# Kernel tuning notes

Hardware: AMD Instinct MI355X
Metric: run time of the kernel (lower is better)

The kernel has to match this reference:

```python
import math
import jax, jax.numpy as jnp
from jax import lax


D_MODEL = 2048
BATCH = 4
SEQ = 4096
DEPTH = 4

GRID_W = 64
CTX_LEN = 256
BRANCH_WIDTH = D_MODEL // 2
N_BRANCH = 3
A_DH = 64
A_DV = 2 * A_DH
A_HEADS = BRANCH_WIDTH // A_DV
A_QK_WIDTH = A_HEADS * 2 * A_DH
A_SCALE = A_DH ** -0.5
A_Q_BLOCK = 128
ROPE_THETA = 10000.0
ROPE_PAIRS = A_DH // 4
LAMBDA_STD = 0.1
B_CHUNK = 128
B_GROUPS = 8
B_GDIM = BRANCH_WIDTH // B_GROUPS
C_WINDOWS = (2, 4, 8, 16)
C_GROUPS = len(C_WINDOWS)
C_GDIM = BRANCH_WIDTH // C_GROUPS
FFN_HIDDEN = ((8 * D_MODEL + 3 * 256 - 1) // (3 * 256)) * 256
ALPHA = (2 * DEPTH) ** 0.25
BETA = (8 * DEPTH) ** -0.25
LN_EPS = 1e-6
Q_OFF = 0
K_OFF = Q_OFF + A_QK_WIDTH
V_OFF = K_OFF + A_QK_WIDTH
V_END = V_OFF + BRANCH_WIDTH
BU_OFF = V_END
C_OFF = BU_OFF + 2 * BRANCH_WIDTH
G_OFF = C_OFF + BRANCH_WIDTH
IN_WIDTH = G_OFF + N_BRANCH * D_MODEL


f32 = jnp.float32


def norm_only(x):
    xf = x.astype(f32)
    mu = jnp.mean(xf, -1, keepdims=True)
    var = jnp.mean(jnp.square(xf - mu), -1, keepdims=True)
    return ((xf - mu) * lax.rsqrt(var + LN_EPS)).astype(x.dtype)


def layer_norm(x, g, b):
    xf = x.astype(f32)
    mu = jnp.mean(xf, -1, keepdims=True)
    var = jnp.mean(jnp.square(xf - mu), -1, keepdims=True)
    return ((xf - mu) * lax.rsqrt(var + LN_EPS) * g + b).astype(x.dtype)


def rms_norm(x, g):
    xf = x.astype(f32)
    return (xf * lax.rsqrt(jnp.mean(jnp.square(xf), -1, keepdims=True) + LN_EPS) * g).astype(x.dtype)


def adaln(cond, w, b, n_chunks):
    width = n_chunks * D_MODEL
    return jax.nn.silu(cond) @ w[:, :width] + b[:width]


def axial_rope_tables(row, col):
    inv = ROPE_THETA ** (-jnp.arange(ROPE_PAIRS, dtype=f32) / ROPE_PAIRS)
    ang = jnp.stack([row.astype(f32)[:, None] * inv, col.astype(f32)[:, None] * inv], axis=1)
    return jnp.cos(ang), jnp.sin(ang)


def apply_rope(x, cos, sin):
    xr = x.reshape(x.shape[:-1] + (2, 2, ROPE_PAIRS)).astype(f32)
    x1, x2 = xr[..., 0, :], xr[..., 1, :]
    cb, sb = cos[:, None, None], sin[:, None, None]
    out = jnp.stack([x1 * cb - x2 * sb, x1 * sb + x2 * cb], axis=-2)
    return out.reshape(x.shape).astype(x.dtype)


def heads_qk(z):
    return z.reshape(z.shape[0], z.shape[1], A_HEADS, 2, A_DH)


def heads_v(z):
    return z.reshape(z.shape[0], z.shape[1], A_HEADS, A_DV)


def diff_attention(q, k, v, lam):
    s = jnp.einsum('bqhmd,bkhmd->bhmqk', q, k).astype(f32) * A_SCALE
    p = jax.nn.softmax(s, axis=-1)
    a = (p[:, :, 0] - lam * p[:, :, 1]).astype(v.dtype)
    return jnp.einsum('bhqk,bkhd->bqhd', a, v)


def latent_diff_attention(q, k, v, lam):
    bsz, n, h, m, d = q.shape
    nblk = n // A_Q_BLOCK
    qb = jnp.moveaxis(q.reshape(bsz, nblk, A_Q_BLOCK, h, m, d), 1, 0)
    ob = lax.map(lambda blk: diff_attention(blk, k, v, lam), qb)
    return jnp.moveaxis(ob, 0, 1).reshape(bsz, n, h, v.shape[-1])


def diff_post(o, g, lam_init):
    o = rms_norm(o, g) * (1.0 - lam_init)
    return o.reshape(o.shape[0], o.shape[1], BRANCH_WIDTH)


def gmlp_branch(z_uv, ln_g, ln_b, w_s, b_s):
    z = jax.nn.gelu(z_uv, approximate=False)
    u, v = z[..., :BRANCH_WIDTH], z[..., BRANCH_WIDTH:]
    v = layer_norm(v, ln_g, ln_b)
    bsz, n, _ = v.shape
    v = v.reshape(bsz, n // B_CHUNK, B_CHUNK, B_GROUPS, B_GDIM)
    s = jnp.einsum('gij,bnjgc->bnigc', w_s, v) + b_s.T[:, :, None]
    return u * s.reshape(bsz, n, BRANCH_WIDTH)


def pool_branch(z, w_pool, scale):
    bsz, n, _ = z.shape
    zf = z.reshape(bsz, n, C_GROUPS, C_GDIM).astype(f32)
    cs = jnp.concatenate([jnp.zeros_like(zf[:, :1]), jnp.cumsum(zf, axis=1)], axis=1)
    t = jnp.arange(n)
    pooled = []
    for g, w in enumerate(C_WINDOWS):
        lo = jnp.clip(t - w // 2, 0, n)
        hi = jnp.clip(t - w // 2 + w, 0, n)
        cs_g = cs[:, :, g]
        pooled.append((cs_g[:, hi] - cs_g[:, lo]) / (hi - lo).astype(f32)[None, :, None])
    d = (jnp.stack(pooled, axis=2) - zf).astype(z.dtype)
    y = jnp.einsum('blgc,gcd->blgd', d, w_pool)
    return y.reshape(bsz, n, BRANCH_WIDTH) * scale


def merge_branches(z_gate, y_a, y_b, y_c, w_branch, w_out):
    bsz, n, _ = z_gate.shape
    ys = jnp.stack([y_a, y_b, y_c], axis=2)
    proj = jnp.einsum('blnw,nwd->blnd', ys, w_branch)
    gates = jax.nn.sigmoid(z_gate.reshape(bsz, n, N_BRANCH, D_MODEL))
    return jnp.sum(gates * proj, axis=2) @ w_out


def swiglu(h, w_gu, w_down):
    z = h @ w_gu
    return (jax.nn.silu(z[..., :FFN_HIDDEN]) * z[..., FFN_HIDDEN:]) @ w_down


def setup_inputs(seed: int = 0) -> dict:
    key = jax.random.key(seed)
    ks = jax.random.split(key, 24)

    def nrm(k, shape, scale):
        return jax.random.normal(k, shape, f32) * scale

    return {
        'x': nrm(ks[0], (BATCH, SEQ, D_MODEL), 1.0),
        'c': nrm(ks[1], (BATCH, D_MODEL), 1.0),
        'ctx': nrm(ks[2], (BATCH, CTX_LEN, D_MODEL), 1.0),
        'c_ctx': nrm(ks[3], (D_MODEL,), 1.0),
        'w_ada': nrm(ks[4], (DEPTH, D_MODEL, 6 * D_MODEL), 0.5 * D_MODEL ** -0.5),
        'b_ada': nrm(ks[5], (DEPTH, 6 * D_MODEL), 0.02),
        'w_in': nrm(ks[6], (DEPTH, D_MODEL, IN_WIDTH), D_MODEL ** -0.5),
        'lam_qk': nrm(ks[7], (DEPTH, 4, A_DH), LAMBDA_STD),
        'subln_g': 1.0 + nrm(ks[8], (DEPTH, A_DV), 0.1),
        'gmlp_ln_g': 1.0 + nrm(ks[9], (DEPTH, BRANCH_WIDTH), 0.1),
        'gmlp_ln_b': nrm(ks[10], (DEPTH, BRANCH_WIDTH), 0.02),
        'w_spatial': nrm(ks[11], (DEPTH, B_GROUPS, B_CHUNK, B_CHUNK), B_CHUNK ** -0.5),
        'b_spatial': 1.0 + nrm(ks[12], (DEPTH, B_GROUPS, B_CHUNK), 0.1),
        'w_pool': nrm(ks[13], (DEPTH, C_GROUPS, C_GDIM, C_GDIM), C_GDIM ** -0.5),
        'pool_scale': 1.0 + nrm(ks[14], (DEPTH, BRANCH_WIDTH), 0.1),
        'w_branch': nrm(ks[15], (DEPTH, N_BRANCH, BRANCH_WIDTH, D_MODEL), BRANCH_WIDTH ** -0.5),
        'w_out': nrm(ks[16], (DEPTH, D_MODEL, D_MODEL), BETA * D_MODEL ** -0.5),
        'ln1_g': 1.0 + nrm(ks[17], (DEPTH, D_MODEL), 0.1),
        'ln1_b': nrm(ks[18], (DEPTH, D_MODEL), 0.02),
        'w_gu': nrm(ks[19], (DEPTH, D_MODEL, 2 * FFN_HIDDEN), D_MODEL ** -0.5),
        'w_down': nrm(ks[20], (DEPTH, FFN_HIDDEN, D_MODEL), BETA * FFN_HIDDEN ** -0.5),
        'ln2_g': 1.0 + nrm(ks[21], (DEPTH, D_MODEL), 0.1),
        'ln2_b': nrm(ks[22], (DEPTH, D_MODEL), 0.02),
    }


def reference(x, c, ctx, c_ctx, w_ada, b_ada, w_in, lam_qk, subln_g, gmlp_ln_g, gmlp_ln_b,
              w_spatial, b_spatial, w_pool, pool_scale, w_branch, w_out, ln1_g, ln1_b,
              w_gu, w_down, ln2_g, ln2_b):
    n_lat = x.shape[1]
    rows = n_lat // GRID_W
    row = jnp.repeat(jnp.arange(rows), GRID_W)
    col = jnp.tile(jnp.arange(GRID_W), rows)
    cos, sin = axial_rope_tables(row, col)

    x = norm_only(x)
    ctx = norm_only(ctx)

    for l in range(DEPTH):
        last = l == DEPTH - 1
        lam_init = 0.8 - 0.6 * math.exp(-0.3 * l)
        lq = lam_qk[l].astype(f32)
        lam = jnp.exp(jnp.sum(lq[0] * lq[1])) - jnp.exp(jnp.sum(lq[2] * lq[3])) + lam_init

        sh_m, sc_m, g_m, sh_f, sc_f, g_f = jnp.split(adaln(c, w_ada[l], b_ada[l], 6)[:, None, :], 6, axis=-1)
        n_ctx_mod = 2 if last else 6
        mods_c = jnp.split(adaln(c_ctx, w_ada[l], b_ada[l], n_ctx_mod), n_ctx_mod, axis=-1)

        h = x * (1.0 + sc_m) + sh_m
        hc = ctx * (1.0 + mods_c[1]) + mods_c[0]
        z = h @ w_in[l]
        if last:
            zc_kv = hc @ w_in[l][:, K_OFF:V_END]
        else:
            zc = hc @ w_in[l]
            zc_kv = zc[..., K_OFF:V_END]
        k_c = heads_qk(zc_kv[..., :A_QK_WIDTH])
        v_c = heads_v(zc_kv[..., A_QK_WIDTH:])

        q = apply_rope(heads_qk(z[..., Q_OFF:K_OFF]), cos, sin)
        k = apply_rope(heads_qk(z[..., K_OFF:V_OFF]), cos, sin)
        v = heads_v(z[..., V_OFF:V_END])
        k_all = jnp.concatenate([k_c, k], axis=1)
        v_all = jnp.concatenate([v_c, v], axis=1)
        y_a = diff_post(latent_diff_attention(q, k_all, v_all, lam), subln_g[l], lam_init)
        y_b = gmlp_branch(z[..., BU_OFF:C_OFF], gmlp_ln_g[l], gmlp_ln_b[l], w_spatial[l], b_spatial[l])
        y_c = pool_branch(z[..., C_OFF:G_OFF], w_pool[l], pool_scale[l])
        out = merge_branches(z[..., G_OFF:], y_a, y_b, y_c, w_branch[l], w_out[l])
        x = layer_norm(ALPHA * x + g_m * out, ln1_g[l], ln1_b[l])

        hf = x * (1.0 + sc_f) + sh_f
        x = layer_norm(ALPHA * x + g_f * swiglu(hf, w_gu[l], w_down[l]), ln2_g[l], ln2_b[l])

        if not last:
            _, _, g_mc, sh_fc, sc_fc, g_fc = mods_c
            q_c = heads_qk(zc[..., Q_OFF:K_OFF])
            y_ac = diff_post(diff_attention(q_c, k_c, v_c, lam), subln_g[l], lam_init)
            y_bc = gmlp_branch(zc[..., BU_OFF:C_OFF], gmlp_ln_g[l], gmlp_ln_b[l], w_spatial[l], b_spatial[l])
            y_cc = pool_branch(zc[..., C_OFF:G_OFF], w_pool[l], pool_scale[l])
            out_c = merge_branches(zc[..., G_OFF:], y_ac, y_bc, y_cc, w_branch[l], w_out[l])
            ctx = layer_norm(ALPHA * ctx + g_mc * out_c, ln1_g[l], ln1_b[l])
            hfc = ctx * (1.0 + sc_fc) + sh_fc
            ctx = layer_norm(ALPHA * ctx + g_fc * swiglu(hfc, w_gu[l], w_down[l]), ln2_g[l], ln2_b[l])

    return x
```

## Files before the change

### kernel.hip

```cpp
#include <hip/hip_runtime.h>
#include <cstdio>
#include <cstdint>
#include <cmath>
namespace pg8 {
#define PG8_LAS __attribute__((address_space(3)))
typedef unsigned short bf16_t;
typedef short bf16x8 __attribute__((ext_vector_type(8)));
typedef float f32x4 __attribute__((ext_vector_type(4)));
typedef unsigned u32x4 __attribute__((ext_vector_type(4)));
constexpr int BM = 256, BK = 64, HALF = 128, HTB = HALF * BK * 2  , STAGE_BYTES = 8 * HTB, NXCD = 8, WGM = 8;

__host__ __device__ __forceinline__ int lds_byte(int r, int c) { const int st = (r >> 4) * 2 + (c >> 5), rr = r & 15, cc = c & 31, ob = rr * 64 + cc * 2; return st * 1024 + (ob ^ (((ob >> 9) & 1) << 5)); }
__host__ __device__ __forceinline__ void stage_rc(int b, int& R, int& C) { const int st = b / 1024, sb = b % 1024, swz = sb ^ (((sb >> 9) & 1) << 5); R = (st >> 1) * 16 + swz / 64; C = (st & 1) * 32 + (swz % 64) / 2; }
__host__ __device__ __forceinline__ int perm32(int rho) { const int n = rho >> 4, i = rho & 15; return 8 * (i >> 2) + 4 * n + (i & 3); }

struct Unit { int pm, pn, ka; };
struct Gemm { const bf16_t* A; const bf16_t* Bt; int M, N, K, lda, ldb; };

struct StaticOrder {
    int nM, nN, nwg, G, c;
    __host__ __device__ void init(int M, int N, int G_, int c_) { nM = M / BM; nN = N / BM; nwg = nM * nN; G = G_; c = c_; }
    __host__ __device__ bool next(int i, Unit& u) const {
        const long L = (long)i * G + c; if (L >= nwg) return false;
        int wgid = (int)L; { const int q = nwg / NXCD, r = nwg % NXCD, xcd = wgid % NXCD, off = wgid / NXCD; wgid = (xcd < r ? xcd * (q + 1) : r * (q + 1) + (xcd - r) * q) + off; }
        const int nig = WGM * nN, gid = wgid / nig, fm = gid * WGM, gsz = (nM - fm) < WGM ? (nM - fm) : WGM;
        u.pm = fm + ((wgid % nig) % gsz); u.pn = (wgid % nig) / gsz; u.ka = 0; return true;
    }
    __device__ __forceinline__ void a_ready(const Unit&) const {}
    __device__ __forceinline__ void done(const Unit&) const {}
};

struct SplitOrder {
    int nsplit, klen, G, c, pm0, ntile;
    __host__ __device__ void init(int pm0_, int ntile_, int nsplit_, int klen_, int G_, int c_) { pm0 = pm0_; ntile = ntile_; nsplit = nsplit_; klen = klen_; G = G_; c = c_; }
    __host__ __device__ bool next(int i, Unit& u) const { const int L = i * G + c; if (L >= ntile * nsplit) return false; const int tt = L / nsplit; u.pm = pm0 + (tt & 3); u.pn = tt >> 2; u.ka = (L - tt * nsplit) * klen; return true; }
    __device__ __forceinline__ void a_ready(const Unit&) const {}
    __device__ __forceinline__ void done(const Unit&) const {}
};
__device__ __forceinline__ unsigned cvt_pk_bf16(float lo, float hi) { unsigned r; asm volatile("v_cvt_pk_bf16_f32 %0, %1, %2" : "=v"(r) : "v"(lo), "v"(hi)); return r; }
typedef float f32x2 __attribute__((ext_vector_type(2)));
__device__ __forceinline__ f32x2 gelu_pk(f32x2 v) {
    const f32x2 av = __builtin_elementwise_abs(v), d = av * 0.2316418882f + 1.0f;
    f32x2 t; t.x = __builtin_amdgcn_rcpf(d.x); t.y = __builtin_amdgcn_rcpf(d.y);
    f32x2 q = t * 0.5307027145f + (-0.7265760135f); q = q * t + 0.7107068705f; q = q * t + (-0.142248368f); q = q * t + 0.127414796f; q = q * t;
    const f32x2 s = (v * v) * (-0.72134752044f);
    f32x2 e; e.x = __builtin_amdgcn_exp2f(s.x); e.y = __builtin_amdgcn_exp2f(s.y);
    const f32x2 m = v * (q * e), r = v - m;
    f32x2 o; o.x = v.x < 0.f ? m.x : r.x; o.y = v.y < 0.f ? m.y : r.y; return o;
}

typedef unsigned u32x2 __attribute__((ext_vector_type(2)));
__device__ __forceinline__ float bf_lo(unsigned w) { return __uint_as_float(w << 16); }
__device__ __forceinline__ float bf_hi(unsigned w) { return __uint_as_float(w & 0xffff0000u); }
__device__ __forceinline__ void store8_bf16(bf16_t* p, const f32x4 v0, const f32x4 v1) {
    u32x4 w; w.x = cvt_pk_bf16(v0[0], v0[1]); w.y = cvt_pk_bf16(v0[2], v0[3]); w.z = cvt_pk_bf16(v1[0], v1[1]); w.w = cvt_pk_bf16(v1[2], v1[3]); *(u32x4*)p = w;
}
__device__ __forceinline__ float sigmoid_f(float x) { return __builtin_amdgcn_rcpf(1.0f + __builtin_amdgcn_exp2f(x * -1.4426950408889634f)); }

struct EpiInProj {
    static constexpr bool PERM = true, AFTER_DRAIN = false; static constexpr int KSEG = 0;
    bf16_t* Z; const float* rope; float qscale; int ldc; int nlat; bf16_t* Kb; bf16_t* Vb;
    __device__ __forceinline__ void kseg(f32x4 (&)[2][2][4][2], const Unit&, int, int, int, int, int) const {}
    __device__ __forceinline__ void operator()(const f32x4 (&acc)[2][2][4][2], const Unit& u, int wr, int wc, int fr, int fq) const {
        const int pn = u.pn; const int row0 = u.pm * BM + wr * 64 + fr; const int col0 = pn * BM + wc * 32 + 8 * fq;
        if (pn < 8) {
            const float sc = pn < 4 ? qscale : 1.0f;
#pragma unroll
            for (int ai = 0; ai < 2; ++ai)
#pragma unroll
                for (int m = 0; m < 4; ++m) {
                    const int row = row0 + ai * HALF + m * 16; const int t = row & 4095; const int pos = (wc & 1) ? (t & 63) : (t >> 6);
                    f32x4 cs0 = *(const f32x4*)(rope + (pos * 16 + 4 * fq) * 2), cs1 = *(const f32x4*)(rope + (pos * 16 + 4 * fq) * 2 + 4);
                    if (row >= nlat) { cs0 = (f32x4){1.f, 0.f, 1.f, 0.f}; cs1 = cs0; }
                    bf16_t* rowp = Z + (size_t)row * ldc + col0;
                    if (pn >= 4) { const int bb = row < nlat ? (row >> 12) : ((row - nlat) >> 8), key = row < nlat ? 256 + (row & 4095) : ((row - nlat) & 255);
                        rowp = Kb + ((size_t)(bb * 8 + 2 * (pn - 4)) * 4352 + key) * 128 + wc * 32 + 8 * fq; }
#pragma unroll
                    for (int bj = 0; bj < 2; ++bj) {
                        const f32x4 a = acc[ai][bj][m][0], b = acc[ai][bj][m][1];
                        f32x4 o0, o1;
                        o0[0] = (a[0] * cs0[0] - a[1] * cs0[1]) * sc; o0[1] = (a[0] * cs0[1] + a[1] * cs0[0]) * sc;
                        o0[2] = (a[2] * cs0[2] - a[3] * cs0[3]) * sc; o0[3] = (a[2] * cs0[3] + a[3] * cs0[2]) * sc;
                        o1[0] = (b[0] * cs1[0] - b[1] * cs1[1]) * sc; o1[1] = (b[0] * cs1[1] + b[1] * cs1[0]) * sc;
                        o1[2] = (b[2] * cs1[2] - b[3] * cs1[3]) * sc; o1[3] = (b[2] * cs1[3] + b[3] * cs1[2]) * sc;
                        store8_bf16(rowp + (pn >= 4 ? (size_t)bj * 4352 * 128 : (size_t)bj * HALF), o0, o1);
                    }
                }
        } else if (pn < 12) {
#pragma unroll
            for (int ai = 0; ai < 2; ++ai)
#pragma unroll
                for (int m = 0; m < 4; ++m) { const int row = row0 + ai * HALF + m * 16; const int bb = row < nlat ? (row >> 12) : ((row - nlat) >> 8), key = row < nlat ? 256 + (row & 4095) : ((row - nlat) & 255);
                    bf16_t* rowp = Vb + ((size_t)(bb * 8 + 2 * (pn - 8)) * 4352 + key) * 128 + wc * 32 + 8 * fq;
#pragma unroll
                    for (int bj = 0; bj < 2; ++bj) store8_bf16(rowp + (size_t)bj * 4352 * 128, acc[ai][bj][m][0], acc[ai][bj][m][1]); }
        } else if (pn >= 20 && pn < 24) {
#pragma unroll
            for (int ai = 0; ai < 2; ++ai)
#pragma unroll
                for (int m = 0; m < 4; ++m) { bf16_t* rowp = Z + (size_t)(row0 + ai * HALF + m * 16) * ldc + col0;
#pragma unroll
                    for (int bj = 0; bj < 2; ++bj) store8_bf16(rowp + bj * HALF, acc[ai][bj][m][0], acc[ai][bj][m][1]); }
        } else if (pn < 20) {
#pragma unroll
            for (int ai = 0; ai < 2; ++ai)
#pragma unroll
                for (int m = 0; m < 4; ++m) { bf16_t* rowp = Z + (size_t)(row0 + ai * HALF + m * 16) * ldc + col0;
#pragma unroll
                    for (int bj = 0; bj < 2; ++bj) { const f32x4 v0 = acc[ai][bj][m][0], v1 = acc[ai][bj][m][1];
                        const f32x2 a = gelu_pk((f32x2){v0[0], v0[1]}), b = gelu_pk((f32x2){v0[2], v0[3]}), c = gelu_pk((f32x2){v1[0], v1[1]}), d = gelu_pk((f32x2){v1[2], v1[3]});
                        store8_bf16(rowp + bj * HALF, (f32x4){a.x, a.y, b.x, b.y}, (f32x4){c.x, c.y, d.x, d.y}); } }
        } else {
#pragma unroll
            for (int ai = 0; ai < 2; ++ai)
#pragma unroll
                for (int m = 0; m < 4; ++m) { bf16_t* rowp = Z + (size_t)(row0 + ai * HALF + m * 16) * ldc + col0;
#pragma unroll
                    for (int bj = 0; bj < 2; ++bj) { const f32x4 v0 = acc[ai][bj][m][0], v1 = acc[ai][bj][m][1]; f32x4 o0, o1;
#pragma unroll
                        for (int i = 0; i < 4; ++i) { o0[i] = __builtin_fmaxf(sigmoid_f(v0[i]), 1e-12f); o1[i] = __builtin_fmaxf(sigmoid_f(v1[i]), 1e-12f); }
                        store8_bf16(rowp + bj * HALF, o0, o1); } }
        }
    }
};

struct EpiGate {
    static constexpr bool PERM = true, AFTER_DRAIN = false; static constexpr int KSEG = 16;
    const bf16_t* G; int ldg; bf16_t* O; int ldo;
    __device__ __forceinline__ void kseg(f32x4 (&acc)[2][2][4][2], const Unit& u, int seg, int wr, int wc, int fr, int fq) const {
        const int row0 = u.pm * BM + wr * 64 + fr; const int col0 = u.pn * BM + wc * 32 + 8 * fq;
#pragma unroll
        for (int ai = 0; ai < 2; ++ai)
#pragma unroll
            for (int m = 0; m < 4; ++m) { const bf16_t* gp = G + (size_t)(row0 + ai * HALF + m * 16) * ldg + (seg - 1) * 2048 + col0;
#pragma unroll
                for (int bj = 0; bj < 2; ++bj) { const u32x4 ga = *(const u32x4*)(gp + bj * HALF), gb = *(const u32x4*)(gp + 2048 + bj * HALF);
                    f32x4 r0, r1;
                    r0[0] = bf_lo(ga.x) * __builtin_amdgcn_rcpf(bf_lo(gb.x)); r0[1] = bf_hi(ga.x) * __builtin_amdgcn_rcpf(bf_hi(gb.x));
                    r0[2] = bf_lo(ga.y) * __builtin_amdgcn_rcpf(bf_lo(gb.y)); r0[3] = bf_hi(ga.y) * __builtin_amdgcn_rcpf(bf_hi(gb.y));
                    r1[0] = bf_lo(ga.z) * __builtin_amdgcn_rcpf(bf_lo(gb.z)); r1[1] = bf_hi(ga.z) * __builtin_amdgcn_rcpf(bf_hi(gb.z));
                    r1[2] = bf_lo(ga.w) * __builtin_amdgcn_rcpf(bf_lo(gb.w)); r1[3] = bf_hi(ga.w) * __builtin_amdgcn_rcpf(bf_hi(gb.w));
                    acc[ai][bj][m][0] *= r0; acc[ai][bj][m][1] *= r1; }
                asm volatile("" ::: "memory"); }
    }
    __device__ __forceinline__ void operator()(const f32x4 (&acc)[2][2][4][2], const Unit& u, int wr, int wc, int fr, int fq) const {
        const int row0 = u.pm * BM + wr * 64 + fr; const int col0 = u.pn * BM + wc * 32 + 8 * fq;
#pragma unroll
        for (int ai = 0; ai < 2; ++ai)
#pragma unroll
            for (int m = 0; m < 4; ++m) { const size_t row = (size_t)(row0 + ai * HALF + m * 16); const bf16_t* gp = G + row * ldg + 2 * 2048 + col0; bf16_t* op = O + row * ldo + col0;
#pragma unroll
                for (int bj = 0; bj < 2; ++bj) { const u32x4 g = *(const u32x4*)(gp + bj * HALF);
                    const f32x4 g0 = (f32x4){bf_lo(g.x), bf_hi(g.x), bf_lo(g.y), bf_hi(g.y)}, g1 = (f32x4){bf_lo(g.z), bf_hi(g.z), bf_lo(g.w), bf_hi(g.w)};
                    store8_bf16(op + bj * HALF, acc[ai][bj][m][0] * g0, acc[ai][bj][m][1] * g1); }
                asm volatile("" ::: "memory"); }
    }
};

template <bool SLAB> struct EpiResidT {
    static constexpr bool PERM = !SLAB, AFTER_DRAIN = false; static constexpr int KSEG = 0;
    const float* gv; int gstride; void* Tw; int ldc; int klen, nlat;
    __device__ __forceinline__ void kseg(f32x4 (&)[2][2][4][2], const Unit&, int, int, int, int, int) const {}
    __device__ __forceinline__ void operator()(const f32x4 (&acc)[2][2][4][2], const Unit& u, int wr, int wc, int fr, int fq) const {
        const int row0 = u.pm * BM + wr * 64 + fr; const int grp = u.pm < 64 ? (u.pm >> 4) : 4;
        if constexpr (SLAB) {
            const int col0 = u.pn * BM + wc * 32 + 4 * fq;
            f32x4 g[2][2];
#pragma unroll
            for (int bj = 0; bj < 2; ++bj)
#pragma unroll
                for (int n = 0; n < 2; ++n) g[bj][n] = *(const f32x4*)(gv + (size_t)grp * gstride + col0 + bj * HALF + n * 16);
#pragma unroll
            for (int ai = 0; ai < 2; ++ai)
#pragma unroll
                for (int m = 0; m < 4; ++m) { float* pp = (float*)Tw + ((size_t)(u.ka / klen) * 1024 + (size_t)(row0 + ai * HALF + m * 16 - nlat)) * ldc + col0;
#pragma unroll
                    for (int bj = 0; bj < 2; ++bj)
#pragma unroll
                        for (int n = 0; n < 2; ++n) *(f32x4*)(pp + bj * HALF + n * 16) = g[bj][n] * acc[ai][bj][m][n]; }
        } else {
            const int col0 = u.pn * BM + wc * 32 + 8 * fq;
            f32x4 g[2][2];
#pragma unroll
            for (int bj = 0; bj < 2; ++bj)
#pragma unroll
                for (int n = 0; n < 2; ++n) g[bj][n] = *(const f32x4*)(gv + (size_t)grp * gstride + col0 + bj * HALF + n * 4);
#pragma unroll
            for (int ai = 0; ai < 2; ++ai)
#pragma unroll
                for (int m = 0; m < 4; ++m) { bf16_t* tp = (bf16_t*)Tw + (size_t)(row0 + ai * HALF + m * 16) * ldc + col0;
#pragma unroll
                    for (int bj = 0; bj < 2; ++bj) store8_bf16(tp + bj * HALF, g[bj][0] * acc[ai][bj][m][0], g[bj][1] * acc[ai][bj][m][1]); }
        }
    }
};

struct EpiSwiglu {
    static constexpr bool PERM = true, AFTER_DRAIN = false; static constexpr int KSEG = 0;
    bf16_t* H; int ldc;
    __device__ __forceinline__ void kseg(f32x4 (&)[2][2][4][2], const Unit&, int, int, int, int, int) const {}
    __device__ __forceinline__ void operator()(const f32x4 (&acc)[2][2][4][2], const Unit& u, int wr, int wc, int fr, int fq) const {
        const int row0 = u.pm * BM + wr * 64 + fr, col0 = u.pn * HALF + wc * 32 + 8 * fq;
#pragma unroll
        for (int ai = 0; ai < 2; ++ai)
#pragma unroll
            for (int m = 0; m < 4; ++m) { bf16_t* rowp = H + (size_t)(row0 + ai * HALF + m * 16) * ldc + col0; f32x4 o[2];
#pragma unroll
                for (int n = 0; n < 2; ++n) { const f32x4 gt = acc[ai][0][m][n], up = acc[ai][1][m][n];
#pragma unroll
                    for (int i = 0; i < 4; ++i) o[n][i] = gt[i] * sigmoid_f(gt[i]) * up[i]; }
                store8_bf16(rowp, o[0], o[1]); }
    }
};
template <class Epi, class Sched, bool ALIGN_EPI = false, bool SP2 = false>
__device__ __forceinline__ void gemm_phase(PG8_LAS unsigned char* lds, const Gemm g, const Sched& S, const Epi& E) {
    int tid_ = threadIdx.x; asm volatile("" : "+v"(tid_));
    const int tid = tid_, wid = __builtin_amdgcn_readfirstlane(tid >> 6), lane = tid & 63, wr = wid >> 2, wc = wid & 3, fr = lane & 15, fq = lane >> 4;
    const int K = g.K, nt = K / BK;
    unsigned voffA[2], voffB[2];
#pragma unroll
    for (int i = 0; i < 2; ++i) { int R, C; stage_rc(tid * 16 + i * 8192, R, C); const int Rb = Epi::PERM ? ((R & ~31) + perm32(R & 31)) : R;
        voffA[i] = (unsigned)(R * g.lda + C) * 2u; voffB[i] = (unsigned)(Rb * g.ldb + C) * 2u; }
    const size_t kstep = (size_t)(BK * 2);
    const size_t hstepA = (size_t)HALF * g.lda * 2, hstepB = (size_t)HALF * g.ldb * 2;
    const size_t tstepA = 2 * hstepA, tstepB = 2 * hstepB;
    const unsigned ldsw = (unsigned)wid * 1024u;
    const int aoff = lds_byte(wr * 64 + fr, fq * 8), boff = lds_byte(wc * 32 + fr, fq * 8);
#define PG8_SA(b, h) (((b) * 2 + (h)) * HTB)
#define PG8_SB(b, h) ((4 + (b) * 2 + (h)) * HTB)
#define PG8_STAGE(bufoff, gbase, voff) do { _Pragma("unroll") for (int _i = 0; _i < 2; ++_i) \
        __builtin_amdgcn_global_load_lds((const unsigned*)((const char*)(gbase) + (voff)[_i]), (PG8_LAS unsigned*)(lds + (bufoff) + ldsw + _i * 8192), 16, 0, 0); } while (0)
#define PG8_LDA(dst, b, h) do { _Pragma("unroll") for (int m = 0; m < 4; ++m) _Pragma("unroll") for (int k = 0; k < 2; ++k) dst[m][k] = *(const PG8_LAS bf16x8*)(lds + PG8_SA(b, h) + aoff + m * 2048 + k * 1024); } while (0)
#define PG8_LDB(dst, b, h) do { _Pragma("unroll") for (int n = 0; n < 2; ++n) _Pragma("unroll") for (int k = 0; k < 2; ++k) dst[n][k] = *(const PG8_LAS bf16x8*)(lds + PG8_SB(b, h) + boff + n * 2048 + k * 1024); } while (0)
#define PG8_MMA(ai, bj, At, Bt) do { __builtin_amdgcn_s_setprio(1); _Pragma("unroll") for (int m = 0; m < 4; ++m) _Pragma("unroll") for (int n = 0; n < 2; ++n) _Pragma("unroll") for (int k = 0; k < 2; ++k) \
        acc[ai][bj][m][n] = __builtin_amdgcn_mfma_f32_16x16x32_bf16(Bt[n][k], At[m][k], acc[ai][bj][m][n], 0, 0, 0); __builtin_amdgcn_s_setprio(0); } while (0)
#define PG8_WAIT_V(n) asm volatile("s_waitcnt vmcnt(" #n ")" ::: "memory")
#define PG8_WAIT_L(n) asm volatile("s_waitcnt lgkmcnt(" #n ")" ::: "memory")
#define PG8_BAR __builtin_amdgcn_s_barrier()
#define PG8_SCHED __builtin_amdgcn_sched_barrier(0)
    Unit cur, nxt; int ui = 0;
    if (!S.next(0, cur)) return;
    f32x4 acc[2][2][4][2];
#pragma unroll
    for (int a = 0; a < 2; ++a)
#pragma unroll
        for (int b = 0; b < 2; ++b)
#pragma unroll
            for (int m = 0; m < 4; ++m)
#pragma unroll
                for (int n = 0; n < 2; ++n) acc[a][b][m][n] = (f32x4){0.f, 0.f, 0.f, 0.f};
    bf16x8 At[4][2], B0[2][2], B1[2][2];
    const char* cA = (const char*)g.A + (size_t)cur.pm * tstepA + (size_t)cur.ka * 2; const char* cB = (const char*)g.Bt + (size_t)cur.pn * tstepB + (size_t)cur.ka * 2;
    S.a_ready(cur);
    if constexpr (SP2) {
        PG8_STAGE(PG8_SB(0, 0), cB, voffB); PG8_STAGE(PG8_SB(0, 1), cB + hstepB, voffB); PG8_STAGE(PG8_SA(0, 0), cA, voffA); PG8_STAGE(PG8_SA(0, 1), cA + hstepA, voffA);
        if (wr == 1) PG8_BAR;
        PG8_WAIT_V(2); PG8_BAR;
        PG8_STAGE(PG8_SB(1, 0), cB + kstep, voffB); PG8_STAGE(PG8_SA(1, 0), cA + kstep, voffA); PG8_STAGE(PG8_SB(1, 1), cB + hstepB + kstep, voffB);
        PG8_WAIT_V(6); PG8_BAR;
    } else {
        PG8_STAGE(PG8_SB(0, 0), cB, voffB); PG8_STAGE(PG8_SA(0, 0), cA, voffA); PG8_STAGE(PG8_SB(0, 1), cB + hstepB, voffB); PG8_STAGE(PG8_SA(0, 1), cA + hstepA, voffA);
        if (wr == 1) PG8_BAR;
        PG8_WAIT_V(4); PG8_BAR;
        PG8_STAGE(PG8_SB(1, 0), cB + kstep, voffB); PG8_STAGE(PG8_SA(1, 0), cA + kstep, voffA); PG8_STAGE(PG8_SB(1, 1), cB + hstepB + kstep, voffB);
        PG8_WAIT_V(6); PG8_BAR;
    }
    for (;;) {
        const bool has_next = S.next(ui + 1, nxt);
        const char* nA = has_next ? (const char*)g.A + (size_t)nxt.pm * tstepA + (size_t)nxt.ka * 2 : cA; const char* nB = has_next ? (const char*)g.Bt + (size_t)nxt.pn * tstepB + (size_t)nxt.ka * 2 : cB;
        for (int t = 0; t < nt; t += 2) {
            const bool last = (t == nt - 2);
            if constexpr (Epi::KSEG > 0) { if (t > 0 && (t % Epi::KSEG) == 0) E.kseg(acc, cur, t / Epi::KSEG, wr, wc, fr, fq); }
            const char* a1 = cA + (size_t)(t + 1) * kstep;
            const char* a2 = last ? nA : cA + (size_t)(t + 2) * kstep; const char* b2 = last ? nB : cB + (size_t)(t + 2) * kstep;
            const char* a3 = a2 + kstep; const char* b3 = b2 + kstep;
            if (last && has_next) S.a_ready(nxt);
            if constexpr (SP2) {
            PG8_LDB(B0, 0, 0); PG8_LDB(B1, 0, 1); PG8_SCHED; PG8_LDA(At, 0, 0); PG8_STAGE(PG8_SA(1, 1), a1 + hstepA, voffA);
            PG8_WAIT_V(8); PG8_WAIT_L(0); PG8_BAR; PG8_MMA(0, 0, At, B0); PG8_MMA(0, 1, At, B1); PG8_BAR; PG8_SCHED;
            PG8_LDA(At, 0, 1); PG8_STAGE(PG8_SB(0, 0), b2, voffB); PG8_STAGE(PG8_SB(0, 1), b2 + hstepB, voffB); PG8_STAGE(PG8_SA(0, 0), a2, voffA);
            PG8_WAIT_V(8); PG8_WAIT_L(0); PG8_BAR; PG8_MMA(1, 0, At, B0); PG8_MMA(1, 1, At, B1); PG8_BAR; PG8_SCHED;
            PG8_LDB(B0, 1, 0); PG8_LDB(B1, 1, 1); PG8_SCHED; PG8_LDA(At, 1, 0); PG8_STAGE(PG8_SA(0, 1), a2 + hstepA, voffA);
            PG8_WAIT_V(8); PG8_WAIT_L(0); PG8_BAR; PG8_MMA(0, 0, At, B0); PG8_MMA(0, 1, At, B1); PG8_BAR; PG8_SCHED;
            PG8_LDA(At, 1, 1); PG8_STAGE(PG8_SB(1, 0), b3, voffB); PG8_STAGE(PG8_SB(1, 1), b3 + hstepB, voffB); PG8_STAGE(PG8_SA(1, 0), a3, voffA);
            PG8_WAIT_V(8); PG8_WAIT_L(0); PG8_BAR; PG8_MMA(1, 0, At, B0); PG8_MMA(1, 1, At, B1); PG8_BAR; PG8_SCHED;
            } else {
            PG8_LDB(B0, 0, 0); PG8_SCHED; PG8_LDA(At, 0, 0); PG8_STAGE(PG8_SA(1, 1), a1 + hstepA, voffA);
            PG8_WAIT_L(8); PG8_BAR; PG8_WAIT_L(0); PG8_MMA(0, 0, At, B0); PG8_BAR; PG8_SCHED;
            PG8_LDB(B1, 0, 1); PG8_STAGE(PG8_SB(0, 0), b2, voffB);
            PG8_BAR; PG8_WAIT_L(0); PG8_MMA(0, 1, At, B1); PG8_BAR;
            PG8_LDA(At, 0, 1); PG8_STAGE(PG8_SA(0, 0), a2, voffA);
            PG8_BAR; PG8_WAIT_L(0); PG8_MMA(1, 0, At, B0); PG8_BAR; PG8_SCHED;
            PG8_STAGE(PG8_SB(0, 1), b2 + hstepB, voffB);
            PG8_WAIT_V(6); PG8_BAR; PG8_MMA(1, 1, At, B1); PG8_BAR;
            PG8_LDB(B0, 1, 0); PG8_SCHED; PG8_LDA(At, 1, 0); PG8_STAGE(PG8_SA(0, 1), a2 + hstepA, voffA);
            PG8_WAIT_L(8); PG8_BAR; PG8_WAIT_L(0); PG8_MMA(0, 0, At, B0); PG8_BAR; PG8_SCHED;
            PG8_LDB(B1, 1, 1); PG8_STAGE(PG8_SB(1, 0), b3, voffB);
            PG8_BAR; PG8_WAIT_L(0); PG8_MMA(0, 1, At, B1); PG8_BAR;
            PG8_LDA(At, 1, 1); PG8_STAGE(PG8_SA(1, 0), a3, voffA);
            PG8_BAR; PG8_WAIT_L(0); PG8_MMA(1, 0, At, B0); PG8_BAR; PG8_SCHED;
            PG8_STAGE(PG8_SB(1, 1), b3 + hstepB, voffB);
            PG8_WAIT_V(6); PG8_BAR; PG8_MMA(1, 1, At, B1); PG8_BAR;
            }
        }
        if constexpr (ALIGN_EPI) { if (wr == 0) PG8_BAR; }
        if constexpr (!Epi::AFTER_DRAIN) { E(acc, cur, wr, wc, fr, fq); S.done(cur); }
        if (!has_next) break;
#pragma unroll
// ... 431 lines not shown
#pragma unroll
        for (int db = 0; db < 4; ++db)
#pragma unroll
            for (int g4 = 0; g4 < 4; ++g4) { const int d = 32 * db + 8 * g4; const f32x4 gv = *(const f32x4*)(subg + d + 4 * hi);
                v2u w; w.x = cvtpk(o[db][4 * g4 + 0] * rs * gv[0], o[db][4 * g4 + 1] * rs * gv[1]); w.y = cvtpk(o[db][4 * g4 + 2] * rs * gv[2], o[db][4 * g4 + 3] * rs * gv[3]);
                *(GAS v2u*)(yp + d) = w; }
    }
#undef AT_DMAK
#undef AT_DMAV
}

constexpr int GM_ST = 0, GM_VT = 1024, GM_VP = 272;
__device__ __forceinline__ void gmlp_unit(Frame& F, int row0, int l) {
    int tid_ = F.ltid(); asm volatile("" : "+v"(tid_)); const int tid = tid_, lane = tid & 63, wid = __builtin_amdgcn_readfirstlane(F.ltid() >> 6);
    typedef float f32x2v __attribute__((ext_vector_type(2)));
    LAS f32x2v* st = (LAS f32x2v*)(F.lds + GM_ST); LAS unsigned char* vt = F.lds + GM_VT;
    const bf16* Z = F.Z;
    __syncthreads();
#pragma unroll
    for (int hb = 0; hb < 2; ++hb) {
        v4u va[8], vb[8];
#pragma unroll
        for (int i = 0; i < 8; ++i) { const bf16* vp = Z + (size_t)(row0 + wid * 16 + hb * 8 + i) * INW + BU_OFF + BW + lane * 16; va[i] = *(const GAS v4u*)(vp); vb[i] = *(const GAS v4u*)(vp + 8); }
#pragma unroll
        for (int i = 0; i < 8; ++i) { const v4u a = va[i], b2 = vb[i];
            const float x[16] = {bflo(a.x), bfhi(a.x), bflo(a.y), bfhi(a.y), bflo(a.z), bfhi(a.z), bflo(a.w), bfhi(a.w), bflo(b2.x), bfhi(b2.x), bflo(b2.y), bfhi(b2.y), bflo(b2.z), bfhi(b2.z), bflo(b2.w), bfhi(b2.w)};
            float s = 0.f;
#pragma unroll
            for (int e = 0; e < 16; ++e) s += x[e];
            const float mean = wave_sum(s) * (1.0f / 1024.0f); float q = 0.f;
#pragma unroll
            for (int e = 0; e < 16; ++e) { const float dd = x[e] - mean; q += dd * dd; }
            const float rstd = 1.0f / sqrtf(wave_sum(q) * (1.0f / 1024.0f) + LN_EPS);
            if (lane == 0) st[wid * 16 + hb * 8 + i] = (f32x2v){mean, rstd}; }
    }
    const float* lng = F.gln_g + (size_t)l * BW; const float* lnb = F.gln_b + (size_t)l * BW;
    const int j = tid & 127, cc = tid >> 7;
    const int fr = lane & 15, fq = lane >> 4, tok = wid * 16 + fr;
    const bf16* vsrc = Z + (size_t)(row0 + j) * INW + BU_OFF + BW + cc * 32;
    v4u vr[4];
#pragma unroll
    for (int q4 = 0; q4 < 4; ++q4) vr[q4] = *(const GAS v4u*)(vsrc + q4 * 8);
    __syncthreads();
    const f32x2v sj = st[j];
#pragma unroll 1
    for (int g = 0; g < 8; ++g) {
        bf16x8 wf[4]; v2u uu[8];
        const bf16* wg = F.Wsp + ((size_t)l * 8 + g) * 16384 + (size_t)tok * 128 + fq * 8;
#pragma unroll
        for (int ks = 0; ks < 4; ++ks) wf[ks] = *(const GAS bf16x8*)(wg + ks * 32);
        const bf16* up = Z + (size_t)(row0 + tok) * INW + BU_OFF + g * 128 + 4 * fq;
#pragma unroll
        for (int ct = 0; ct < 8; ++ct) uu[ct] = *(const GAS v2u*)(up + ct * 16);
        const float bias = F.b_sp[((size_t)l * 8 + g) * 128 + tok];
#pragma unroll
        for (int q4 = 0; q4 < 4; ++q4) { const v4u a = vr[q4]; const int c0 = cc * 32 + q4 * 8;
            const f32x4 g0 = *(const f32x4*)(lng + g * 128 + c0), g1 = *(const f32x4*)(lng + g * 128 + c0 + 4), b0 = *(const f32x4*)(lnb + g * 128 + c0), b1 = *(const f32x4*)(lnb + g * 128 + c0 + 4);
            const float xv[8] = {bflo(a.x), bfhi(a.x), bflo(a.y), bfhi(a.y), bflo(a.z), bfhi(a.z), bflo(a.w), bfhi(a.w)};
#pragma unroll
            for (int e = 0; e < 8; ++e) { const float gg = e < 4 ? g0[e & 3] : g1[e & 3], bb = e < 4 ? b0[e & 3] : b1[e & 3]; const float y = (xv[e] - sj.x) * sj.y * gg + bb;
                *(LAS bf16*)(vt + (c0 + e) * GM_VP + j * 2) = (bf16)f2bf(y); } }
        if (g < 7) {
#pragma unroll
            for (int q4 = 0; q4 < 4; ++q4) vr[q4] = *(const GAS v4u*)(vsrc + (g + 1) * 128 + q4 * 8);
        }
        __syncthreads();
#pragma unroll
        for (int ct = 0; ct < 8; ++ct) { f32x4 acc = {0.f, 0.f, 0.f, 0.f};
#pragma unroll
            for (int ks = 0; ks < 4; ++ks) { const bf16x8 af = *(const LAS bf16x8*)(vt + (ct * 16 + fr) * GM_VP + (ks * 32 + fq * 8) * 2); acc = __builtin_amdgcn_mfma_f32_16x16x32_bf16(af, wf[ks], acc, 0, 0, 0); }
            const v2u u2 = uu[ct];
            v2u w; w.x = cvtpk(bflo(u2.x) * (acc[0] + bias), bfhi(u2.x) * (acc[1] + bias)); w.y = cvtpk(bflo(u2.y) * (acc[2] + bias), bfhi(u2.y) * (acc[3] + bias));
            *(GAS v2u*)(F.Y + (size_t)(row0 + tok) * YW + BW + g * 128 + ct * 16 + 4 * fq) = w; }
        __syncthreads();
    }
}

constexpr int PL_DP = 528;
template <int GI> __device__ __forceinline__ void pool_unit(Frame& F, int row0, int l) {
    int tid_ = F.ltid(); asm volatile("" : "+v"(tid_)); const int tid = tid_, lane = tid & 63, wid = __builtin_amdgcn_readfirstlane(F.ltid() >> 6);
    LAS unsigned char* dt = F.lds;
    const bf16* Z = F.Z;
    constexpr int W = 2 << GI, HW = W / 2, NR = 8 + W - 1;
    const int seqlen = row0 < MLAT ? SEQ : CTXL; const int s0 = row0 < MLAT ? (row0 & ~(SEQ - 1)) : MLAT + ((row0 - MLAT) & ~(CTXL - 1));
    const int fr = lane & 15, fq = lane >> 4;
    bf16x8 wa[8][2];
    { const bf16* wp = F.Wpool + ((size_t)l * 4 + GI) * 65536 + (size_t)(wid * 32 + fr) * 256 + fq * 8;
#pragma unroll
      for (int ks = 0; ks < 8; ++ks) { wa[ks][0] = *(const GAS bf16x8*)(wp + ks * 32); wa[ks][1] = *(const GAS bf16x8*)(wp + 16 * 256 + ks * 32); } }
    __syncthreads();
    { const int ch = tid & 31, tg = tid >> 5;
      const bf16* zc = Z + C_OFF + GI * 256 + ch * 8; const int p0 = row0 - s0 + tg * 8;
      v4u rw[NR];
#pragma unroll
      for (int k = 0; k < NR; ++k) { const int q = p0 - HW + k; const bool ok = (q >= 0) && (q < seqlen); const int qq = ok ? q : p0; const v4u a = *(const GAS v4u*)(zc + (size_t)(s0 + qq) * INW); rw[k] = ok ? a : (v4u){0u, 0u, 0u, 0u}; }
      float sum[8] = {0.f, 0.f, 0.f, 0.f, 0.f, 0.f, 0.f, 0.f};
#pragma unroll
      for (int k = 0; k < W; ++k) { const v4u a = rw[k]; sum[0] += bflo(a.x); sum[1] += bfhi(a.x); sum[2] += bflo(a.y); sum[3] += bfhi(a.y); sum[4] += bflo(a.z); sum[5] += bfhi(a.z); sum[6] += bflo(a.w); sum[7] += bfhi(a.w); }
#pragma unroll
      for (int i = 0; i < 8; ++i) { const int p = p0 + i; const int lo = p - HW < 0 ? 0 : p - HW; const int hi = p - HW + W > seqlen ? seqlen : p - HW + W; const float inv = 1.0f / (float)(hi - lo);
          const v4u zz = rw[i + HW];
          v4u o; o.x = pk2(sum[0] * inv - bflo(zz.x), sum[1] * inv - bfhi(zz.x)); o.y = pk2(sum[2] * inv - bflo(zz.y), sum[3] * inv - bfhi(zz.y));
          o.z = pk2(sum[4] * inv - bflo(zz.z), sum[5] * inv - bfhi(zz.z)); o.w = pk2(sum[6] * inv - bflo(zz.w), sum[7] * inv - bfhi(zz.w));
          *(LAS v4u*)(dt + (tg * 8 + i) * PL_DP + ch * 16) = o;
          if (i < 7) { const v4u a = rw[i + W], b = rw[i];
              sum[0] += bflo(a.x) - bflo(b.x); sum[1] += bfhi(a.x) - bfhi(b.x); sum[2] += bflo(a.y) - bflo(b.y); sum[3] += bfhi(a.y) - bfhi(b.y);
              sum[4] += bflo(a.z) - bflo(b.z); sum[5] += bfhi(a.z) - bfhi(b.z); sum[6] += bflo(a.w) - bflo(b.w); sum[7] += bfhi(a.w) - bfhi(b.w); } } }
    __syncthreads();
    { f32x4 acc[2][8];
#pragma unroll
      for (int a = 0; a < 2; ++a)
#pragma unroll
          for (int tt = 0; tt < 8; ++tt) acc[a][tt] = (f32x4){0.f, 0.f, 0.f, 0.f};
#pragma unroll
      for (int ks = 0; ks < 8; ++ks) {
#pragma unroll
          for (int tt = 0; tt < 8; ++tt) { const bf16x8 bfr = *(const LAS bf16x8*)(dt + (tt * 16 + fr) * PL_DP + (ks * 32 + fq * 8) * 2);
              acc[0][tt] = __builtin_amdgcn_mfma_f32_16x16x32_bf16(wa[ks][0], bfr, acc[0][tt], 0, 0, 0); acc[1][tt] = __builtin_amdgcn_mfma_f32_16x16x32_bf16(wa[ks][1], bfr, acc[1][tt], 0, 0, 0); } }
      const float* ps = F.pool_scale + (size_t)l * BW + GI * 256;
#pragma unroll
      for (int a = 0; a < 2; ++a) { const int dd = wid * 32 + a * 16 + 4 * fq; const f32x4 sc = *(const f32x4*)(ps + dd);
#pragma unroll
          for (int tt = 0; tt < 8; ++tt) { const f32x4 v = acc[a][tt] * sc; v2u wv; wv.x = cvtpk(v[0], v[1]); wv.y = cvtpk(v[2], v[3]);
              *(GAS v2u*)(F.Y + (size_t)(row0 + tt * 16 + fr) * YW + 2 * BW + GI * 256 + dd) = wv; } } }
}
__device__ __forceinline__ void pool_dispatch(Frame& F, int row0, int g, int l) {
    if (g == 0) pool_unit<0>(F, row0, l); else if (g == 1) pool_unit<1>(F, row0, l); else if (g == 2) pool_unit<2>(F, row0, l); else pool_unit<3>(F, row0, l);
}

#ifndef MIXM
#define MIXM 7
#endif
__device__ __forceinline__ void phase_mixers(Frame& F, int l, float lam_init) {
    const bool last = (l == DEPTH - 1);
    float d01 = 0.f, d23 = 0.f; const float* lq = F.lam_qk + (size_t)l * 256;
    for (int i = 0; i < 64; ++i) { d01 += lq[i] * lq[64 + i]; d23 += lq[128 + i] * lq[192 + i]; }
    const float lam = __expf(d01) - __expf(d23) + lam_init; const float oscale = 1.0f - lam_init;
    const float* subg = F.subln_g + (size_t)l * 128;
#ifndef REP_ATT
#define REP_ATT 1
#endif
#ifndef REP_GP
#define REP_GP 1
#endif
#pragma nounroll
    for (int i = 0; i < 5 * REP_ATT; ++i) { const int uid = F.vcu + F.G * (i % 5);
        if (!(MIXM & 1)) continue;
        if (uid < 1024) attn_unit(F, uid >> 8, (uid >> 5) & 7, uid & 31, false, lam, oscale, subg);
        else if (!last && uid < 1088) attn_unit(F, (uid - 1024) >> 4, ((uid - 1024) >> 1) & 7, uid & 1, true, lam, oscale, subg); }
    const int nchunk = last ? MLAT / 128 : MTOT / 128;
#pragma nounroll
    for (int rgp = 0; rgp < REP_GP; ++rgp) {
    if (MIXM & 2) for (int cidx = F.G - 1 - F.vcu; cidx < nchunk; cidx += F.G) gmlp_unit(F, cidx * 128, l);
    if (MIXM & 4) for (int u = F.vcu; u < nchunk * 4; u += F.G) pool_dispatch(F, (u >> 2) * 128, u & 3, l);
    }
    __syncthreads();
}

#ifndef MK_ONE_LAUNCH
#define MK_ONE_LAUNCH 1
#endif
constexpr int NPHASE = 3 + 8 * DEPTH;
struct Args { const float* in[23]; float* out; unsigned char* ws; int ph_lo, ph_hi; float lam_init[4]; };
__global__ void __launch_bounds__(NWAVES * 64, 2) fwd(Args args) {
    extern __shared__ __attribute__((aligned(16))) unsigned char lds[];
    Frame F;
    F.lds = (LAS unsigned char*)lds;
    F.MISC = (volatile LAS unsigned*)(F.lds + MISC_OFF);
    F.G = gridDim.x; { const int bx = blockIdx.x; F.bx = bx; F.vcu = (F.G % 8 == 0) ? (bx % 8) * (F.G / 8) + bx / 8 : bx; }
    unsigned char* ws = args.ws;
    F.ctl = (gu32*)(ws + WS_CTL);
    frame_ptrs(F);
    for (int u = F.ltid(); u < (LDS_BYTES - LDSCTL_OFF) / 4; u += NWAVES * 64) ((LAS unsigned*)(F.lds + LDSCTL_OFF))[u] = 0u;
    __syncthreads();
#if MK_ONE_LAUNCH
    constexpr int lo = 0, hi = NPHASE; constexpr bool use_bar = true;
#else
    const int lo = args.ph_lo, hi = args.ph_hi;
    const bool use_bar = (hi - lo) > 1;
#endif
    XcdBarrier bar; bar.bar = (unsigned*)(F.ctl + CW_BAR); bar.x = 0; bar.st = nullptr;
    if (use_bar) bar = xcd_barrier_post((unsigned*)(F.ctl + CW_BAR), F.MISC + 8);
#ifndef PHM
#define PHM 0xFFFF
#endif
#define IN(k) (lo <= (k) && (k) < hi)
#define KIND(b) ((PHM >> (b)) & 1)
#ifndef REP_MASK
#define REP_MASK 0
#endif
#define NREP(b) (((REP_MASK >> (b)) & 1) ? 2 : 1)
#define BARRIER() do { XcdBarrier b_ = bar; asm volatile("" : "+s"(b_.x)); xcd_barrier(b_); } while (0)
#define SEAM(k) do { if (IN(k) && IN((k) + 1)) BARRIER(); } while (0)

    if (KIND(0) && IN(0)) { for (int rep = 0; rep < NREP(0); ++rep) { frame_ptrs(F); phase_a1(F); if (rep + 1 < NREP(0)) BARRIER(); } } SEAM(0);
    if (KIND(1) && IN(1)) { frame_ptrs(F); phase_a2(F); } SEAM(1);
    if (KIND(2) && IN(2)) { frame_ptrs(F); phase_a3(F); } SEAM(2);

#pragma nounroll
    for (int l = 0; l < DEPTH; ++l) {
        const int pb = 3 + 8 * l; const bool last = (l == DEPTH - 1);
        { int g_ = F.G, v_ = F.vcu, b_ = F.bx; asm volatile("" : "+s"(g_), "+s"(v_), "+s"(b_)); F.G = g_; F.vcu = v_; F.bx = b_; }
        const int Mrows = last ? MLAT : MTOT;
        if (KIND(3) && IN(pb + 0)) for (int rep = 0; rep < NREP(3); ++rep) { if (rep) BARRIER(); frame_ptrs(F);
            pg8::Gemm g{F.HA, F.Win + (size_t)l * INW * D, MTOT, INW, D, D, D}; pg8::StaticOrder S; S.init(MTOT, INW, F.G, F.bx);
            pg8::EpiInProj E{F.Z, F.rope, QSCALE, INW, MLAT, F.KB, F.VB};
            pg8::gemm_phase<pg8::EpiInProj, pg8::StaticOrder, true, true>(F.lds + RING_OFF, g, S, E);
        }
        SEAM(pb + 0);
        if (KIND(4) && IN(pb + 1)) for (int rep = 0; rep < NREP(4); ++rep) { if (rep) BARRIER(); frame_ptrs(F); phase_mixers(F, l, args.lam_init[l]); }
        SEAM(pb + 1);
        if (KIND(5) && IN(pb + 2)) for (int rep = 0; rep < NREP(5); ++rep) { if (rep) BARRIER(); frame_ptrs(F);
            pg8::Gemm g{F.Y, F.Wbr + (size_t)l * D * YW, Mrows, D, YW, YW, YW}; pg8::StaticOrder S; S.init(Mrows, D, F.G, F.bx);
            pg8::EpiGate E{F.Z + G_OFF, INW, F.MG, D};
            pg8::gemm_phase<pg8::EpiGate, pg8::StaticOrder, true, true>(F.lds + RING_OFF, g, S, E);
        }
        SEAM(pb + 2);
        if (KIND(6) && IN(pb + 3)) for (int rep = 0; rep < NREP(6); ++rep) { if (rep) BARRIER(); frame_ptrs(F);
            void* tw = rep ? (void*)(F.Z + (size_t)134 * MiB) : (void*)F.Y;
            { pg8::Gemm g{F.MG, F.Wout + (size_t)l * D * D, MLAT, D, D, D, D}; pg8::StaticOrder S; S.init(MLAT, D, F.G, F.bx);
              pg8::EpiResidT<false> E{F.mods + (size_t)l * 5 * INW + 2 * D, INW, tw, D, 1, MLAT};
              pg8::gemm_phase<pg8::EpiResidT<false>, pg8::StaticOrder, true, true>(F.lds + RING_OFF, g, S, E); }
            if (!last) { pg8::Gemm g{F.MG, F.Wout + (size_t)l * D * D, MTOT, D, 256, D, D}; pg8::SplitOrder S; S.init(MLAT / 256, 32, 8, 256, F.G, F.bx);
              pg8::EpiResidT<true> E{F.mods + (size_t)l * 5 * INW + 2 * D, INW, rep ? (void*)(F.Z + (size_t)170 * MiB) : (void*)(F.Z + (size_t)100 * MiB), D, 256, MLAT};
              pg8::gemm_phase<pg8::EpiResidT<true>, pg8::SplitOrder, true, true>(F.lds + RING_OFF, g, S, E); }
            if (TAILWORK && !last && F.bx >= 32 && rep == 0) ada_partial_layer(F, l + 1, (F.bx - 32) * NWAVES + __builtin_amdgcn_readfirstlane(F.ltid() >> 6), (F.G - 32) * NWAVES);
        }
        SEAM(pb + 3);
        if (KIND(7) && IN(pb + 4)) { frame_ptrs(F); phase_ln(F, F.ln1_g + (size_t)l * D, F.ln1_b + (size_t)l * D, Mrows, false, true, l, 3 * D, last ? 0 : 8); if (TAILWORK && !last) mods_reduce_layer(F, l + 1); }
        SEAM(pb + 4);
        if (KIND(8) && IN(pb + 5)) for (int rep = 0; rep < NREP(8); ++rep) { if (rep) BARRIER(); frame_ptrs(F);
            pg8::Gemm g{F.HA, F.Wgu + (size_t)l * 2 * FFH * D, Mrows, 2 * FFH, D, D, D}; pg8::StaticOrder S; S.init(Mrows, 2 * FFH, F.G, F.bx);
            pg8::EpiSwiglu E{F.Z, FFH};
            pg8::gemm_phase<pg8::EpiSwiglu, pg8::StaticOrder, true, true>(F.lds + RING_OFF, g, S, E);
        }
        SEAM(pb + 5);
        if (KIND(9) && IN(pb + 6)) for (int rep = 0; rep < NREP(9); ++rep) { if (rep) BARRIER(); frame_ptrs(F);
            void* tw = rep ? (void*)(F.Z + (size_t)134 * MiB) : (void*)F.Y;
            { pg8::Gemm g{F.Z, F.Wdn + (size_t)l * D * FFH, MLAT, D, FFH, FFH, FFH}; pg8::StaticOrder S; S.init(MLAT, D, F.G, F.bx);
              pg8::EpiResidT<false> E{F.mods + (size_t)l * 5 * INW + 5 * D, INW, tw, D, 1, MLAT};
              pg8::gemm_phase<pg8::EpiResidT<false>, pg8::StaticOrder, true, true>(F.lds + RING_OFF, g, S, E); }
            if (!last) { pg8::Gemm g{F.Z, F.Wdn + (size_t)l * D * FFH, MTOT, D, FFH / 4, FFH, FFH}; pg8::SplitOrder S; S.init(MLAT / 256, 32, 4, FFH / 4, F.G, F.bx);
              pg8::EpiResidT<true> E{F.mods + (size_t)l * 5 * INW + 5 * D, INW, rep ? (void*)(F.Z + (size_t)170 * MiB) : (void*)(F.Z + (size_t)100 * MiB), D, FFH / 4, MLAT};
              pg8::gemm_phase<pg8::EpiResidT<true>, pg8::SplitOrder, true, true>(F.lds + RING_OFF, g, S, E); }
            if (TAILWORK && !last && F.bx >= 32 && rep == 0) { __syncthreads(); cvt_layer(F, l + 1, (F.bx - 32) * NWAVES + __builtin_amdgcn_readfirstlane(F.ltid() >> 6), (F.G - 32) * NWAVES); }
        }
        SEAM(pb + 6);
        if (KIND(7) && IN(pb + 7)) { frame_ptrs(F); phase_ln(F, F.ln2_g + (size_t)l * D, F.ln2_b + (size_t)l * D, Mrows, last, !last, last ? l : l + 1, 0, last ? 0 : 4); }
        if (!last) SEAM(pb + 7);
    }
#undef IN
#undef SEAM
}

extern "C" void kernel_launch(void* const* d_in, const int* in_sizes, int n_in, void* d_out, int out_size, void* d_ws, size_t ws_size, hipStream_t stream) {
    static int grid = 0;
    if (grid == 0) {
        if (n_in != 23 || in_sizes[0] != MLAT * D || out_size != MLAT * D || ws_size < WS_END) {
            fprintf(stderr, "kernel_launch: unexpected shapes / workspace (n_in %d, in0 %d, out %d, ws %zu, need %zu); nothing launched\n", n_in, n_in > 0 ? in_sizes[0] : -1, out_size, ws_size, (size_t)WS_END); grid = -1; return; }
        int dev = 0, cus = 0, per_cu = 0;
        if (hipGetDevice(&dev) != hipSuccess || hipDeviceGetAttribute(&cus, hipDeviceAttributeMultiprocessorCount, dev) != hipSuccess) { grid = -1; return; }
        if (hipFuncSetAttribute((const void*)fwd, hipFuncAttributeMaxDynamicSharedMemorySize, LDS_BYTES) != hipSuccess) { fprintf(stderr, "kernel_launch: hipFuncSetAttribute failed\n"); grid = -1; return; }
        if (hipOccupancyMaxActiveBlocksPerMultiprocessor(&per_cu, (const void*)fwd, NWAVES * 64, LDS_BYTES) != hipSuccess || per_cu < 1) fprintf(stderr, "kernel_launch: occupancy query reports %d\n", per_cu);
        (void)hipGetLastError();
        grid = cus;
    }
    if (grid < 0) return;
    if (hipMemsetAsync((char*)d_ws + WS_CTL, 0, CTL_ZERO_BYTES, stream) != hipSuccess) return;
    Args a{};
    for (int i = 0; i < 23; ++i) a.in[i] = (const float*)d_in[i];
    a.out = (float*)d_out; a.ws = (unsigned char*)d_ws;
    for (int l = 0; l < DEPTH; ++l) a.lam_init[l] = (float)(0.8 - 0.6 * exp(-0.3 * (double)l));
#if MK_ONE_LAUNCH
    a.ph_lo = 0; a.ph_hi = NPHASE;
    hipLaunchKernelGGL(fwd, dim3(grid), dim3(NWAVES * 64), LDS_BYTES, stream, a);
#else
    for (int p = 0; p < NPHASE; ++p) { a.ph_lo = p; a.ph_hi = p + 1; hipLaunchKernelGGL(fwd, dim3(grid), dim3(NWAVES * 64), LDS_BYTES, stream, a); }
#endif
}
```

Measured before the change: 12.37 ms.

## Batch gate epilogue loads ahead of math and rebalance pool work across idle blocks

The gated GEMM epilogues now issue all global gate loads for a tile into register arrays before doing the divide and multiply, so many loads are in flight together instead of being serialized per row. Separately, pool-branch units are redistributed so that blocks not assigned a gMLP chunk take four pool units each, and the gMLP-busy blocks split the remainder. This aims to shorten the critical path of the mixed branch phase. It costs more live registers in the epilogue, which may add spills or lower occupancy.

New measurement: 12.23 ms. About the same (-1.2%).

```diff
diff --git a/kernel.hip b/kernel.hip
--- a/kernel.hip
+++ b/kernel.hip
@@ -130,30 +130,41 @@
     __device__ __forceinline__ void kseg(f32x4 (&acc)[2][2][4][2], const Unit& u, int seg, int wr, int wc, int fr, int fq) const {
         const int row0 = u.pm * BM + wr * 64 + fr; const int col0 = u.pn * BM + wc * 32 + 8 * fq;
 #pragma unroll
-        for (int ai = 0; ai < 2; ++ai)
+        for (int ai = 0; ai < 2; ++ai) {
+            u32x4 ga[4][2], gb[4][2];
 #pragma unroll
             for (int m = 0; m < 4; ++m) { const bf16_t* gp = G + (size_t)(row0 + ai * HALF + m * 16) * ldg + (seg - 1) * 2048 + col0;
 #pragma unroll
-                for (int bj = 0; bj < 2; ++bj) { const u32x4 ga = *(const u32x4*)(gp + bj * HALF), gb = *(const u32x4*)(gp + 2048 + bj * HALF);
+                for (int bj = 0; bj < 2; ++bj) { ga[m][bj] = *(const u32x4*)(gp + bj * HALF); gb[m][bj] = *(const u32x4*)(gp + 2048 + bj * HALF); } }
+#pragma unroll
+            for (int m = 0; m < 4; ++m)
+#pragma unroll
+                for (int bj = 0; bj < 2; ++bj) { const u32x4 a = ga[m][bj], b = gb[m][bj];
                     f32x4 r0, r1;
-                    r0[0] = bf_lo(ga.x) * __builtin_amdgcn_rcpf(bf_lo(gb.x)); r0[1] = bf_hi(ga.x) * __builtin_amdgcn_rcpf(bf_hi(gb.x));
-                    r0[2] = bf_lo(ga.y) * __builtin_amdgcn_rcpf(bf_lo(gb.y)); r0[3] = bf_hi(ga.y) * __builtin_amdgcn_rcpf(bf_hi(gb.y));
-                    r1[0] = bf_lo(ga.z) * __builtin_amdgcn_rcpf(bf_lo(gb.z)); r1[1] = bf_hi(ga.z) * __builtin_amdgcn_rcpf(bf_hi(gb.z));
-                    r1[2] = bf_lo(ga.w) * __builtin_amdgcn_rcpf(bf_lo(gb.w)); r1[3] = bf_hi(ga.w) * __builtin_amdgcn_rcpf(bf_hi(gb.w));
+                    r0[0] = bf_lo(a.x) * __builtin_amdgcn_rcpf(bf_lo(b.x)); r0[1] = bf_hi(a.x) * __builtin_amdgcn_rcpf(bf_hi(b.x));
+                    r0[2] = bf_lo(a.y) * __builtin_amdgcn_rcpf(bf_lo(b.y)); r0[3] = bf_hi(a.y) * __builtin_amdgcn_rcpf(bf_hi(b.y));
+                    r1[0] = bf_lo(a.z) * __builtin_amdgcn_rcpf(bf_lo(b.z)); r1[1] = bf_hi(a.z) * __builtin_amdgcn_rcpf(bf_hi(b.z));
+                    r1[2] = bf_lo(a.w) * __builtin_amdgcn_rcpf(bf_lo(b.w)); r1[3] = bf_hi(a.w) * __builtin_amdgcn_rcpf(bf_hi(b.w));
                     acc[ai][bj][m][0] *= r0; acc[ai][bj][m][1] *= r1; }
-                asm volatile("" ::: "memory"); }
+            asm volatile("" ::: "memory"); }
     }
     __device__ __forceinline__ void operator()(const f32x4 (&acc)[2][2][4][2], const Unit& u, int wr, int wc, int fr, int fq) const {
         const int row0 = u.pm * BM + wr * 64 + fr; const int col0 = u.pn * BM + wc * 32 + 8 * fq;
+        u32x4 gg[2][4][2];
 #pragma unroll
         for (int ai = 0; ai < 2; ++ai)
 #pragma unroll
-            for (int m = 0; m < 4; ++m) { const size_t row = (size_t)(row0 + ai * HALF + m * 16); const bf16_t* gp = G + row * ldg + 2 * 2048 + col0; bf16_t* op = O + row * ldo + col0;
-#pragma unroll
-                for (int bj = 0; bj < 2; ++bj) { const u32x4 g = *(const u32x4*)(gp + bj * HALF);
+            for (int m = 0; m < 4; ++m) { const bf16_t* gp = G + (size_t)(row0 + ai * HALF + m * 16) * ldg + 2 * 2048 + col0;
+#pragma unroll
+                for (int bj = 0; bj < 2; ++bj) gg[ai][m][bj] = *(const u32x4*)(gp + bj * HALF); }
+#pragma unroll
+        for (int ai = 0; ai < 2; ++ai)
+#pragma unroll
+            for (int m = 0; m < 4; ++m) { bf16_t* op = O + (size_t)(row0 + ai * HALF + m * 16) * ldo + col0;
+#pragma unroll
+                for (int bj = 0; bj < 2; ++bj) { const u32x4 g = gg[ai][m][bj];
                     const f32x4 g0 = (f32x4){bf_lo(g.x), bf_hi(g.x), bf_lo(g.y), bf_hi(g.y)}, g1 = (f32x4){bf_lo(g.z), bf_hi(g.z), bf_lo(g.w), bf_hi(g.w)};
-                    store8_bf16(op + bj * HALF, acc[ai][bj][m][0] * g0, acc[ai][bj][m][1] * g1); }
-                asm volatile("" ::: "memory"); }
+                    store8_bf16(op + bj * HALF, acc[ai][bj][m][0] * g0, acc[ai][bj][m][1] * g1); } }
     }
 };
 
@@ -891,7 +902,11 @@
 #pragma nounroll
     for (int rgp = 0; rgp < REP_GP; ++rgp) {
     if (MIXM & 2) for (int cidx = F.G - 1 - F.vcu; cidx < nchunk; cidx += F.G) gmlp_unit(F, cidx * 128, l);
-    if (MIXM & 4) for (int u = F.vcu; u < nchunk * 4; u += F.G) pool_dispatch(F, (u >> 2) * 128, u & 3, l);
+    if (MIXM & 4) { const int nfree = F.G - nchunk, npool = nchunk * 4;
+        if (nfree > 0 && F.G == 256) {
+            if (F.vcu < nfree) { for (int k = 0; k < 4; ++k) { const int u = F.vcu * 4 + k; if (u < npool) pool_dispatch(F, (u >> 2) * 128, u & 3, l); } }
+            else { for (int u = nfree * 4 + (F.vcu - nfree); u < npool; u += nchunk) pool_dispatch(F, (u >> 2) * 128, u & 3, l); }
+        } else { for (int u = F.vcu; u < npool; u += F.G) pool_dispatch(F, (u >> 2) * 128, u & 3, l); } }
     }
     __syncthreads();
 }
```
